# Kernel optimization log

Hardware: AMD Instinct MI355X
Metric: run time of the kernel (lower is better)

Reference implementation:

```python
"""Hybrid decoder residual block (Griffin-style gated parallel merge).

Inputs:  x (BATCH, SEQ, D_MODEL) float32, mem (BATCH, MEM_LEN, D_MODEL) float32, plus parameters.
Output:  (BATCH, SEQ, D_MODEL).

Per layer:
  h = RMSNorm(x)
  one combined input projection h @ w_in, columns partitioned into:
    [A: q | k | v] sliding-window GQA (window 128) with per-head sinks and a shared T5 relative bias
    [B: q,k,v (short causal conv + SiLU) | z | beta | alpha] chunked gated DeltaNet
    [M: q] 4-head cross-attention into the memory tokens
    [gate_A | gate_B | gate_M] per-channel sigmoid merge gates (D_MODEL each)
  y = sum_i sigmoid(gate_i) * (branch_i @ w_br_i);  x = x + y @ w_o
  x = x + SwiGLU(RMSNorm(x))
final RMSNorm.
"""
import math
import jax, jax.numpy as jnp
from jax import lax

D_MODEL = 4096
BATCH = 2
SEQ = 8192
DEPTH = 1

MEM_LEN = 256
A_HEADS = 32
A_KV_HEADS = 4
A_HEAD_DIM = 64
WINDOW = 128
BLOCK = 128
N_BUCKETS = 32
MAX_DISTANCE = 128
B_HEADS = 16
B_DK = 128
B_DV = 128
CONV_W = 4
CHUNK = 64
M_HEADS = 4
M_HEAD_DIM = 128
D_FF = -(-8 * D_MODEL // (3 * 256)) * 256

A_Q = A_HEADS * A_HEAD_DIM
A_KV = A_KV_HEADS * A_HEAD_DIM
B_QK = B_HEADS * B_DK
B_V = B_HEADS * B_DV
B_CONV = 2 * B_QK + B_V
M_Q = M_HEADS * M_HEAD_DIM
IN_SIZES = (A_Q, A_KV, A_KV, B_CONV, B_V, B_HEADS, B_HEADS, M_Q, D_MODEL, D_MODEL, D_MODEL)
N_IN = sum(IN_SIZES)
EPS = 1e-6
NEG = -1e30


def rms_norm(x, g):
    xf = x.astype(jnp.float32)
    y = xf * lax.rsqrt(jnp.mean(xf * xf, axis=-1, keepdims=True) + EPS)
    return (y * g.astype(jnp.float32)).astype(x.dtype)


def l2_norm(x):
    return x * lax.rsqrt(jnp.sum(x * x, axis=-1, keepdims=True) + EPS)


def split_cols(t, sizes):
    out = []
    off = 0
    for n in sizes:
        out.append(t[..., off:off + n])
        off += n
    return out


def t5_bucket(n):
    max_exact = N_BUCKETS // 2
    nf = jnp.maximum(n, 1).astype(jnp.float32)
    large = max_exact + (jnp.log(nf / max_exact) / math.log(MAX_DISTANCE / max_exact)
                         * (N_BUCKETS - max_exact)).astype(jnp.int32)
    large = jnp.minimum(large, N_BUCKETS - 1)
    return jnp.where(n < max_exact, n, large)


def swa_sink_attention(q, k, v, sink, rel_bias):
    bsz, s_len = q.shape[0], q.shape[1]
    nb = s_len // BLOCK
    grp = A_HEADS // A_KV_HEADS
    qb = q.reshape(bsz, nb, BLOCK, A_KV_HEADS, grp, A_HEAD_DIM)
    kb = k.reshape(bsz, nb, BLOCK, A_KV_HEADS, A_HEAD_DIM)
    vb = v.reshape(bsz, nb, BLOCK, A_KV_HEADS, A_HEAD_DIM)

    def with_prev(t):
        prev = jnp.pad(t[:, :-1], ((0, 0), (1, 0), (0, 0), (0, 0), (0, 0)))
        return jnp.concatenate([prev, t], axis=2)

    kw, vw = with_prev(kb), with_prev(vb)
    s = jnp.einsum('bnqhgd,bnkhd->bnhgqk', qb, kw).astype(jnp.float32) * (A_HEAD_DIM ** -0.5)
    qi = jnp.arange(BLOCK)[:, None]
    kj = jnp.arange(2 * BLOCK)[None, :]
    dist = qi + BLOCK - kj
    band = (dist >= 0) & (dist < WINDOW)
    exists = (jnp.arange(nb)[:, None, None] > 0) | (kj >= BLOCK)[None]
    mask = band[None] & exists
    bias = rel_bias[t5_bucket(jnp.maximum(dist, 0))].astype(jnp.float32)
    bias = bias.transpose(2, 0, 1).reshape(A_KV_HEADS, grp, BLOCK, 2 * BLOCK)
    s = jnp.where(mask[None, :, None, None], s + bias, NEG)
    sk = sink.astype(jnp.float32).reshape(A_KV_HEADS, grp)[:, :, None, None]
    m = jnp.maximum(jnp.max(s, axis=-1, keepdims=True), sk)
    p = jnp.exp(s - m)
    p = p / (jnp.sum(p, axis=-1, keepdims=True) + jnp.exp(sk - m))
    o = jnp.einsum('bnhgqk,bnkhd->bnqhgd', p.astype(v.dtype), vw)
    return o.reshape(bsz, s_len, A_Q)


def causal_conv(x, w):
    s_len = x.shape[1]
    xp = jnp.pad(x, ((0, 0), (CONV_W - 1, 0), (0, 0)))
    y = xp[:, 0:s_len] * w[0]
    for i in range(1, CONV_W):
        y = y + xp[:, i:i + s_len] * w[i]
    return y


def gated_delta_rule(q, k, v, g, beta):
    bsz, s_len, nh, dk = q.shape
    dv = v.shape[-1]
    n = s_len // CHUNK

    def chunk(t):
        return t.reshape(bsz, n, CHUNK, nh, -1).transpose(0, 3, 1, 2, 4)

    q, k, v = chunk(q), chunk(k), chunk(v)
    g = g.reshape(bsz, n, CHUNK, nh).transpose(0, 3, 1, 2)
    beta = beta.reshape(bsz, n, CHUNK, nh).transpose(0, 3, 1, 2)
    gc = jnp.cumsum(g, axis=-1)
    tri = jnp.tril(jnp.ones((CHUNK, CHUNK), dtype=bool))
    strict = jnp.tril(jnp.ones((CHUNK, CHUNK), dtype=bool), -1)
    decay = jnp.exp(jnp.where(tri, gc[..., :, None] - gc[..., None, :], -jnp.inf))
    kb = k * beta[..., None]
    a_mat = jnp.where(strict, jnp.einsum('bhncd,bhnsd->bhncs', kb, k) * decay, 0.0)
    rhs = jnp.concatenate([v * beta[..., None], kb * jnp.exp(gc)[..., None]], axis=-1)
    sol = lax.linalg.triangular_solve(a_mat + jnp.eye(CHUNK, dtype=a_mat.dtype), rhs,
                                      left_side=True, lower=True)
    u, w = sol[..., :dv], sol[..., dv:]
    att = jnp.where(tri, jnp.einsum('bhncd,bhnsd->bhncs', q, k) * decay, 0.0)

    def step(state, inp):
        q_c, k_c, u_c, w_c, att_c, gc_c = inp
        v_new = u_c - jnp.einsum('bhck,bhkv->bhcv', w_c, state)
        o_c = (jnp.einsum('bhck,bhkv->bhcv', q_c * jnp.exp(gc_c)[..., None], state)
               + jnp.einsum('bhcs,bhsv->bhcv', att_c, v_new))
        g_last = gc_c[..., -1:]
        state = (state * jnp.exp(g_last)[..., None]
                 + jnp.einsum('bhck,bhcv->bhkv', k_c * jnp.exp(g_last - gc_c)[..., None], v_new))
        return state, o_c

    xs = tuple(jnp.moveaxis(t, 2, 0) for t in (q, k, u, w, att, gc))
    state0 = jnp.zeros((bsz, nh, dk, dv), jnp.float32)
    _, o = lax.scan(step, state0, xs)
    return o.transpose(1, 0, 3, 2, 4).reshape(bsz, s_len, nh, dv)


def setup_inputs(seed: int = 0) -> dict:
    key = jax.random.key(seed)
    ks = jax.random.split(key, 24)
    f32 = jnp.float32

    def nrm(k, shape, fan_in):
        return jax.random.normal(k, shape, f32) * (fan_in ** -0.5)

    def gain(k, shape):
        return 1.0 + 0.02 * jax.random.normal(k, shape, f32)

    dt = jnp.exp(jax.random.uniform(ks[5], (DEPTH, B_HEADS), f32, math.log(1e-3), math.log(0.1)))
    return {
        'x': jax.random.normal(ks[0], (BATCH, SEQ, D_MODEL), f32),
        'mem': jax.random.normal(ks[1], (BATCH, MEM_LEN, D_MODEL), f32),
        'rel_bias': 0.1 * jax.random.normal(ks[2], (N_BUCKETS, A_HEADS), f32),
        'g_mix': gain(ks[3], (DEPTH, D_MODEL)),
        'w_in': nrm(ks[4], (DEPTH, D_MODEL, N_IN), D_MODEL),
        'conv_w': nrm(ks[6], (DEPTH, CONV_W, B_CONV), CONV_W),
        'a_log': jnp.log(jax.random.uniform(ks[7], (DEPTH, B_HEADS), f32, 1.0, 16.0)),
        'dt_bias': dt + jnp.log(-jnp.expm1(-dt)),
        'g_dn_out': gain(ks[8], (DEPTH, B_DV)),
        'sinks': 0.5 * jax.random.normal(ks[9], (DEPTH, A_HEADS), f32),
        'g_mem': gain(ks[10], (DEPTH, D_MODEL)),
        'w_mem_kv': nrm(ks[11], (DEPTH, D_MODEL, 2 * M_Q), D_MODEL),
        'w_br_a': nrm(ks[12], (DEPTH, A_Q, D_MODEL), A_Q),
        'w_br_b': nrm(ks[13], (DEPTH, B_V, D_MODEL), B_V),
        'w_br_m': nrm(ks[14], (DEPTH, M_Q, D_MODEL), M_Q),
        'w_o': nrm(ks[15], (DEPTH, D_MODEL, D_MODEL), D_MODEL),
        'g_ffn': gain(ks[16], (DEPTH, D_MODEL)),
        'w_ffn_in': nrm(ks[17], (DEPTH, D_MODEL, 2 * D_FF), D_MODEL),
        'w_ffn_out': nrm(ks[18], (DEPTH, D_FF, D_MODEL), D_FF),
        'g_final': gain(ks[19], (D_MODEL,)),
    }


def reference(x, mem, rel_bias, g_mix, w_in, conv_w, a_log, dt_bias, g_dn_out, sinks, g_mem,
              w_mem_kv, w_br_a, w_br_b, w_br_m, w_o, g_ffn, w_ffn_in, w_ffn_out, g_final):
    f32 = jnp.float32
    bsz, s_len, _ = x.shape
    for l in range(DEPTH):
        h = rms_norm(x, g_mix[l])
        proj = h @ w_in[l]
        a_q, a_k, a_v, b_qkv, b_z, b_b, b_a, m_q, gt_a, gt_b, gt_m = split_cols(proj, IN_SIZES)

        o_a = swa_sink_attention(a_q.reshape(bsz, s_len, A_HEADS, A_HEAD_DIM),
                                 a_k.reshape(bsz, s_len, A_KV_HEADS, A_HEAD_DIM),
                                 a_v.reshape(bsz, s_len, A_KV_HEADS, A_HEAD_DIM),
                                 sinks[l], rel_bias)

        qkv = jax.nn.silu(causal_conv(b_qkv, conv_w[l])).astype(f32)
        bq, bk, bv = split_cols(qkv, (B_QK, B_QK, B_V))
        bq = l2_norm(bq.reshape(bsz, s_len, B_HEADS, B_DK)) * (B_DK ** -0.5)
        bk = l2_norm(bk.reshape(bsz, s_len, B_HEADS, B_DK))
        bv = bv.reshape(bsz, s_len, B_HEADS, B_DV)
        beta = jax.nn.sigmoid(b_b.astype(f32))
        g = -jnp.exp(a_log[l].astype(f32)) * jax.nn.softplus(b_a.astype(f32) + dt_bias[l].astype(f32))
        o_b = gated_delta_rule(bq, bk, bv, g, beta)
        o_b = rms_norm(o_b, g_dn_out[l]) * jax.nn.silu(b_z.reshape(bsz, s_len, B_HEADS, B_DV).astype(f32))
        o_b = o_b.reshape(bsz, s_len, B_V).astype(x.dtype)

        mk, mv = split_cols(rms_norm(mem, g_mem[l]) @ w_mem_kv[l], (M_Q, M_Q))
        mk = mk.reshape(bsz, MEM_LEN, M_HEADS, M_HEAD_DIM)
        mv = mv.reshape(bsz, MEM_LEN, M_HEADS, M_HEAD_DIM)
        sm = jnp.einsum('bshd,bmhd->bhsm', m_q.reshape(bsz, s_len, M_HEADS, M_HEAD_DIM), mk)
        pm = jax.nn.softmax(sm.astype(f32) * (M_HEAD_DIM ** -0.5), axis=-1).astype(x.dtype)
        o_m = jnp.einsum('bhsm,bmhd->bshd', pm, mv).reshape(bsz, s_len, M_Q)

        y = (jax.nn.sigmoid(gt_a) * (o_a @ w_br_a[l])
             + jax.nn.sigmoid(gt_b) * (o_b @ w_br_b[l])
             + jax.nn.sigmoid(gt_m) * (o_m @ w_br_m[l]))
        x = x + y @ w_o[l]

        gate, up = split_cols(rms_norm(x, g_ffn[l]) @ w_ffn_in[l], (D_FF, D_FF))
        x = x + (jax.nn.silu(gate) * up) @ w_ffn_out[l]
    return rms_norm(x, g_final)
```

## Files before the change

kernel.hip:

```cpp
#include <hip/hip_runtime.h>
#include <cstdio>

#ifndef GEMM_MODE
#define GEMM_MODE 1
#endif
#ifndef MK_ONE_LAUNCH
#define MK_ONE_LAUNCH 1
#endif

#define LAS __attribute__((address_space(3)))
#define GAS __attribute__((address_space(1)))
typedef unsigned short bf16_t;
typedef short bf16x8 __attribute__((ext_vector_type(8)));
typedef float f32x4 __attribute__((ext_vector_type(4)));
typedef float f32x2 __attribute__((ext_vector_type(2)));
typedef unsigned u32x4 __attribute__((ext_vector_type(4)));
typedef unsigned u32x2 __attribute__((ext_vector_type(2)));

constexpr int DM = 4096, BATCH = 2, SEQ = 8192, M = BATCH * SEQ, MEMLEN = 256, MEMROWS = BATCH * MEMLEN;
constexpr int N_IN = 23584, NP_IN = 23808;
constexpr int DFF = 11008, KCAT = 4608;
constexpr int A_HEADS = 32, A_KVH = 4, A_HD = 64, WINDOW = 128;
constexpr int B_HEADS = 16, B_DK = 128;
constexpr int M_HEADS = 4, M_HD = 128;
// ... 159 lines not shown
            PG8_STAGE(PG8_SB(0, 1), b2 + hstepB, voffB);
            PG8_WAIT_V(6); PG8_BAR; PG8_MMA(1, 1, At, B1); PG8_BAR;
            PG8_LDB(B0, 1, 0); PG8_SCHED; PG8_LDA(At, 1, 0); PG8_STAGE(PG8_SA(0, 1), a2 + hstepA, voffA);
            PG8_WAIT_L(8); PG8_BAR; PG8_WAIT_L(0); PG8_MMA(0, 0, At, B0); PG8_BAR; PG8_SCHED;
            PG8_LDB(B1, 1, 1); PG8_STAGE(PG8_SB(1, 0), b3, voffB);
            PG8_BAR; PG8_WAIT_L(0); PG8_MMA(0, 1, At, B1); PG8_BAR;
            PG8_LDA(At, 1, 1); PG8_STAGE(PG8_SA(1, 0), a3, voffA);
            PG8_BAR; PG8_WAIT_L(0); PG8_MMA(1, 0, At, B0); PG8_BAR; PG8_SCHED;
            PG8_STAGE(PG8_SB(1, 1), b3 + hstepB, voffB);
            PG8_WAIT_V(6); PG8_BAR; PG8_MMA(1, 1, At, B1); PG8_BAR;
            }
        }
        if constexpr (ALIGN_EPI) { if (wr == 0) PG8_BAR; }
        E(acc, cur, wr, wc, fr, fq); S.done(cur);
        if (!has_next) break;
#pragma unroll
        for (int a = 0; a < 2; ++a)
#pragma unroll
            for (int b = 0; b < 2; ++b)
#pragma unroll
                for (int m = 0; m < 4; ++m)
#pragma unroll
                    for (int n = 0; n < 2; ++n) acc[a][b][m][n] = (f32x4){0.f, 0.f, 0.f, 0.f};
        cur = nxt; cA = nA; cB = nB; ++ui;
        if constexpr (ALIGN_EPI) { if (wr == 1) PG8_BAR; }
    }
    PG8_WAIT_V(0);
    if constexpr (!ALIGN_EPI) { if (wr == 0) PG8_BAR; }
    PG8_BAR;
#undef PG8_SA
#undef PG8_SB
#undef PG8_STAGE
#undef PG8_LDA
#undef PG8_LDB
#undef PG8_MMA
#undef PG8_WAIT_V
#undef PG8_WAIT_L
#undef PG8_BAR
#undef PG8_SCHED
#undef PG8_ATILE
#undef PG8_BTILE
}

__device__ __forceinline__ size_t gate_frag_off(int g, int pm, int pn, int s, int tid) { return ((((size_t)(g * 64 + pm) * 16 + pn) * 16 + s) * 512 + tid) * 8; }
__device__ __forceinline__ unsigned gate_q4(const f32x4 v) {
    unsigned r = 0;
#pragma unroll
    for (int j = 0; j < 4; ++j) { const float s = __builtin_amdgcn_rcpf(1.0f + __expf(-v[j])); const float q = fminf(fmaxf(s * 255.0f + 0.5f, 1.0f), 255.0f); r |= (unsigned)q << (8 * j); }
    return r;
}
__device__ __forceinline__ float gate_b(unsigned w, int k) { return (float)((w >> (8 * k)) & 0xffu); }
struct EpiInProj {
    static constexpr bool PERM = true, HOOK = false; static constexpr int H1 = -1, H2 = -1;
    bf16_t* acat; bf16_t* kva; bf16_t* bqkv; bf16_t* gates; float* ba; bf16_t* mkv;
    __device__ __forceinline__ void hook(f32x4 (&)[2][2][4][2], const Unit&, int, int, int, int, int) {}
    __device__ __forceinline__ void operator()(const f32x4 (&acc)[2][2][4][2], const Unit& u, int wr, int wc, int fr, int fq) const {
        const int row0 = u.pm * BM + wr * 64 + fr;
        bf16_t* base; int ldc, colt; const int pn = u.pn;
        if (u.sel) { base = mkv; ldc = 1024; colt = pn * 256; }
        else if (pn < 8) { base = acat; ldc = KCAT; colt = pn * 256; }
        else if (pn < 10) { base = kva; ldc = 512; colt = (pn - 8) * 256; }
        else if (pn < 34) { base = bqkv; ldc = 6144; colt = (pn - 10) * 256; }
        else if (pn < 42) { base = acat; ldc = KCAT; colt = 2048 + (pn - 34) * 256; }
        else if (pn < 44) { base = acat; ldc = KCAT; colt = 4096 + (pn - 42) * 256; }
        else if (pn < 92) { base = gates; ldc = 12288; colt = (pn - 44) * 256; }
        else {
            if (wc == 0) {
#pragma unroll
                for (int ai = 0; ai < 2; ++ai)
#pragma unroll
                    for (int m = 0; m < 4; ++m) { float* rowp = ba + (size_t)(row0 + ai * HALF + m * 16) * 32 + 8 * fq;
                        *(f32x4*)(rowp) = acc[ai][0][m][0]; *(f32x4*)(rowp + 4) = acc[ai][0][m][1]; }
            }
            return;
        }
        const int col0 = colt + wc * 32 + 8 * fq; const bool tiled = (base == acat), isgate = (base == gates);
#pragma unroll
        for (int ai = 0; ai < 2; ++ai)
#pragma unroll
            for (int m = 0; m < 4; ++m) { const int r = row0 + ai * HALF + m * 16;
#pragma unroll
                for (int bj = 0; bj < 2; ++bj) { f32x4 v0 = acc[ai][bj][m][0], v1 = acc[ai][bj][m][1];
                    if (isgate) {
                        u32x2 wq; wq.x = gate_q4(v0); wq.y = gate_q4(v1);
                        *(u32x2*)((unsigned char*)base + gate_frag_off((pn - 44) >> 4, u.pm, (pn - 44) & 15, (ai * 4 + m) * 2 + bj, (wr * 4 + wc) * 64 + fq * 16 + fr)) = wq;
                        continue; }
                    u32x4 w; w.x = cvt_pk_bf16(v0[0], v0[1]); w.y = cvt_pk_bf16(v0[2], v0[3]); w.z = cvt_pk_bf16(v1[0], v1[1]); w.w = cvt_pk_bf16(v1[2], v1[3]);
                    bf16_t* p = tiled ? base + tiled_off(r, col0 + bj * HALF, KCAT / 64) : base + (size_t)r * ldc + col0 + bj * HALF;
                    *(u32x4*)p = w; } }
    }
};

struct EpiMerge {
    static constexpr bool PERM = true, HOOK = true; static constexpr int H1 = 32, H2 = 64;
    const bf16_t* gates; bf16_t* y;
    __device__ __forceinline__ void hook(f32x4 (&acc)[2][2][4][2], const Unit& u, int t, int wr, int wc, int fr, int fq) const {
        const int gsel = (t == H1) ? 0 : 1; const int tid_ = (wr * 4 + wc) * 64 + fq * 16 + fr;
        const unsigned char* gpb = (const unsigned char*)gates + gate_frag_off(gsel, u.pm, u.pn, 0, tid_); const unsigned char* gnb = (const unsigned char*)gates + gate_frag_off(gsel + 1, u.pm, u.pn, 0, tid_);
        u32x2 gp[16], gn[16];
#pragma unroll
        for (int sl = 0; sl < 16; ++sl) { gp[sl] = *(const u32x2*)(gpb + (size_t)sl * 4096); gn[sl] = *(const u32x2*)(gnb + (size_t)sl * 4096); }
        asm volatile("" ::: "memory");
#pragma unroll
        for (int sl = 0; sl < 16; ++sl) { const int ai = sl >> 3, m = (sl >> 1) & 3, bj = sl & 1;
#pragma unroll
            for (int n = 0; n < 2; ++n) { const unsigned wp = n ? gp[sl].y : gp[sl].x, wn = n ? gn[sl].y : gn[sl].x;
#pragma unroll
                for (int k = 0; k < 4; ++k) acc[ai][bj][m][n][k] *= gate_b(wp, k) * __builtin_amdgcn_rcpf(gate_b(wn, k)); } }
        asm volatile("" ::: "memory");
    }
    __device__ __forceinline__ void operator()(const f32x4 (&acc)[2][2][4][2], const Unit& u, int wr, int wc, int fr, int fq) const {
        const int row0 = u.pm * BM + wr * 64 + fr, col0 = u.pn * BM + wc * 32 + 8 * fq;
        const unsigned char* gmb = (const unsigned char*)gates + gate_frag_off(2, u.pm, u.pn, 0, (wr * 4 + wc) * 64 + fq * 16 + fr);
        u32x2 gm[16];
#pragma unroll
        for (int sl = 0; sl < 16; ++sl) gm[sl] = *(const u32x2*)(gmb + (size_t)sl * 4096);
        asm volatile("" ::: "memory");
#pragma unroll
        for (int sl = 0; sl < 16; ++sl) { const int ai = sl >> 3, m = (sl >> 1) & 3, bj = sl & 1; const size_t r = (size_t)(row0 + ai * HALF + m * 16); float o[8];
#pragma unroll
            for (int k = 0; k < 4; ++k) { o[k] = acc[ai][bj][m][0][k] * (gate_b(gm[sl].x, k) * (1.0f / 255.0f)); o[4 + k] = acc[ai][bj][m][1][k] * (gate_b(gm[sl].y, k) * (1.0f / 255.0f)); }
            u32x4 w; w.x = cvt_pk_bf16(o[0], o[1]); w.y = cvt_pk_bf16(o[2], o[3]); w.z = cvt_pk_bf16(o[4], o[5]); w.w = cvt_pk_bf16(o[6], o[7]);
            *(u32x4*)(y + tiled_off((int)r, col0 + bj * HALF, DM / 64)) = w; }
    }
};

struct EpiWo {
    static constexpr bool PERM = true, HOOK = false; static constexpr int H1 = -1, H2 = -1;
    const float* xin; bf16_t* x1b; float* part;
    __device__ __forceinline__ void hook(f32x4 (&)[2][2][4][2], const Unit&, int, int, int, int, int) {}
    __device__ __forceinline__ void operator()(const f32x4 (&acc)[2][2][4][2], const Unit& u, int wr, int wc, int fr, int fq) const {
        const int row0 = u.pm * BM + wr * 64 + fr, col0 = u.pn * BM + wc * 32 + 8 * fq;
#pragma unroll
        for (int ai = 0; ai < 2; ++ai) {
#pragma unroll
            for (int mp = 0; mp < 2; ++mp) {
            f32x4 xv[2][2][2];
#pragma unroll
            for (int m2 = 0; m2 < 2; ++m2)
#pragma unroll
                for (int bj = 0; bj < 2; ++bj)
#pragma unroll
                    for (int n = 0; n < 2; ++n) xv[m2][bj][n] = *(const f32x4*)(xin + (size_t)(row0 + ai * HALF + (2 * mp + m2) * 16) * DM + col0 + bj * HALF + n * 4);
            asm volatile("" ::: "memory");
#pragma unroll
            for (int m2 = 0; m2 < 2; ++m2) { const int m = 2 * mp + m2; const int r = row0 + ai * HALF + m * 16; float s = 0.f;
#pragma unroll
                for (int bj = 0; bj < 2; ++bj) { u32x4 wx;
#pragma unroll
                    for (int n = 0; n < 2; ++n) { const f32x4 x1 = xv[m2][bj][n] + acc[ai][bj][m][n];
                        s += (x1[0] * x1[0] + x1[1] * x1[1]) + (x1[2] * x1[2] + x1[3] * x1[3]);
                        wx[2 * n] = cvt_pk_bf16(x1[0], x1[1]); wx[2 * n + 1] = cvt_pk_bf16(x1[2], x1[3]); }
                    *(u32x4*)(x1b + tiled_off(r, col0 + bj * HALF, DM / 64)) = wx; }
                s += __shfl_xor(s, 16); s += __shfl_xor(s, 32);
                if (fq == 0) part[(size_t)(u.pn * 4 + wc) * M + r] = s; }
            asm volatile("" ::: "memory");
            }
        }
    }
};

struct EpiFfnIn {
    static constexpr bool PERM = true, HOOK = false; static constexpr int H1 = -1, H2 = -1;
    bf16_t* hid; const LAS float* rs;
    __device__ __forceinline__ void hook(f32x4 (&)[2][2][4][2], const Unit&, int, int, int, int, int) {}
    __device__ __forceinline__ void operator()(const f32x4 (&acc)[2][2][4][2], const Unit& u, int wr, int wc, int fr, int fq) const {
        const int rl0 = wr * 64 + fr, col0 = u.pn * HALF + wc * 32 + 8 * fq;
#pragma unroll
        for (int ai = 0; ai < 2; ++ai)
#pragma unroll
            for (int m = 0; m < 4; ++m) { const int rl = rl0 + ai * HALF + m * 16; const float sc = rs[rl]; float o[8];
#pragma unroll
                for (int n = 0; n < 2; ++n)
#pragma unroll
                    for (int j = 0; j < 4; ++j) { const float gt = acc[ai][0][m][n][j] * sc, up = acc[ai][1][m][n][j] * sc; o[4 * n + j] = siluf_(gt) * up; }
                u32x4 w; w.x = cvt_pk_bf16(o[0], o[1]); w.y = cvt_pk_bf16(o[2], o[3]); w.z = cvt_pk_bf16(o[4], o[5]); w.w = cvt_pk_bf16(o[6], o[7]);
                *(u32x4*)(hid + tiled_off(u.pm * BM + rl, col0, DFF / 64)) = w;
                asm volatile("" ::: "memory"); }
    }
};
struct RsOrder : StaticOrder {
    const float* part; LAS float* rs; int cur_pm;
    __device__ __forceinline__ void a_ready(const Unit& u) {
        if (u.pm == cur_pm) return;
        cur_pm = u.pm;
        const int tid = threadIdx.x, row = tid >> 1, hf = tid & 1; float s = 0.f;
        const float* p = part + (size_t)(hf * 32) * M + (size_t)u.pm * BM + row;
#pragma unroll 8
        for (int j = 0; j < 32; ++j) s += p[(size_t)j * M];
        s += __shfl_xor(s, 1);
        if (hf == 0) rs[row] = 1.0f / sqrtf(s * (1.0f / DM) + EPS);
        asm volatile("s_waitcnt lgkmcnt(0)" ::: "memory");
    }
};

struct EpiFfnOut {
    static constexpr bool PERM = true, HOOK = false; static constexpr int H1 = -1, H2 = -1;
    bf16_t* x1b; float* part;
    __device__ __forceinline__ void hook(f32x4 (&)[2][2][4][2], const Unit&, int, int, int, int, int) {}
    __device__ __forceinline__ void operator()(const f32x4 (&acc)[2][2][4][2], const Unit& u, int wr, int wc, int fr, int fq) const {
        const int row0 = u.pm * BM + wr * 64 + fr, col0 = u.pn * BM + wc * 32 + 8 * fq;
#pragma unroll
        for (int ai = 0; ai < 2; ++ai) {
// ... 56 lines not shown
__device__ __forceinline__ void xcd_barrier(const XcdBarrier& b) {
    asm volatile("s_waitcnt vmcnt(0)" ::: "memory");
    __syncthreads();
    if (threadIdx.x == 0) {
        unsigned* bar = b.bar;
        __builtin_amdgcn_s_waitcnt(0);
        unsigned nloc = b.st[0], nx = b.st[1];
        if (nloc == 0u) { xcd_barrier_complete(bar, b.x, nloc, nx); b.st[0] = nloc; b.st[1] = nx; }
        const unsigned old = xb_add(&bar[XB_XSUB(b.x)], 1u);
        const unsigned gen = old / nloc;
        if (old + 1u == (gen + 1u) * nloc) {
            __builtin_amdgcn_fence(__ATOMIC_RELEASE, "agent");
            asm volatile("s_waitcnt vmcnt(0)" ::: "memory");
            const unsigned og = xb_add(&bar[XB_TOP], 1u);
            const unsigned tg = og / nx;
            if (og + 1u == (tg + 1u) * nx) xb_add(&bar[XB_TOPGEN], 1u);
            else XB_SPIN(xb_ld(&bar[XB_TOPGEN]) == tg, bar);
            __builtin_amdgcn_fence(__ATOMIC_ACQUIRE, "agent");
            xb_add(&bar[XB_XGEN(b.x)], 1u);
            asm volatile("s_waitcnt vmcnt(0)" ::: "memory");
        } else {
            XB_SPIN(xb_ld(&bar[XB_XGEN(b.x)]) == gen, bar);
            __builtin_amdgcn_fence(__ATOMIC_ACQUIRE, "agent");
            asm volatile("s_waitcnt vmcnt(0)" ::: "memory");
        }
    }
    __syncthreads();
}

struct Args {
    const float *x, *mem, *rel_bias, *g_mix, *w_in, *conv_w, *a_log, *dt_bias, *g_dn_out, *sinks, *g_mem, *w_mem_kv, *w_br_a, *w_br_b, *w_br_m, *w_o, *g_ffn, *w_ffn_in, *w_ffn_out, *g_final;
    float* out; unsigned char* ws; int ph_lo, ph_hi;
};
constexpr int NPHASE = 10;

__device__ __forceinline__ void p0_transpose_item(const float* W, int ldw, int src_col0, int k0, bf16_t* WT, size_t dst_row0, int ldt  , int dst_k0, LAS float* scr, int lane, const float* rowgain = nullptr) {
    if (src_col0 >= 0 && rowgain != nullptr) {
#pragma unroll 8
        for (int i = 0; i < 32; ++i) { const int kk = 2 * i + (lane >> 5); scr[kk * 33 + (lane & 31)] = W[(size_t)(k0 + kk) * ldw + src_col0 + (lane & 31)] * rowgain[k0 + kk]; }
    } else if (src_col0 >= 0) {
#pragma unroll 8
        for (int i = 0; i < 32; ++i) { const int kk = 2 * i + (lane >> 5); scr[kk * 33 + (lane & 31)] = W[(size_t)(k0 + kk) * ldw + src_col0 + (lane & 31)]; }
    } else {
#pragma unroll 8
        for (int i = 0; i < 32; ++i) { const int kk = 2 * i + (lane >> 5); scr[kk * 33 + (lane & 31)] = 0.f; }
    }
    asm volatile("s_waitcnt lgkmcnt(0)" ::: "memory");
    const int c = lane & 7;
#pragma unroll
    for (int j = 0; j < 4; ++j) { const int n = (lane >> 3) + 8 * j; const LAS float* s = scr + (8 * c) * 33 + n;
        u32x4 o; o.x = pk2(s[0 * 33], s[1 * 33]); o.y = pk2(s[2 * 33], s[3 * 33]); o.z = pk2(s[4 * 33], s[5 * 33]); o.w = pk2(s[6 * 33], s[7 * 33]);
        *(u32x4*)(WT + tiled_off((int)dst_row0 + n, dst_k0 + k0 + 8 * c, ldt / 64)) = o; }
    asm volatile("s_waitcnt lgkmcnt(0)" ::: "memory");
}
__device__ __forceinline__ void rms_row_to_bf16(const float* xrow, const float* gain, bf16_t* obase, int row, int lane) {
    const f32x4* xr = (const f32x4*)xrow + lane; const f32x4* gr = (const f32x4*)gain + lane;
    f32x4 v[16]; float s = 0.f;
#pragma unroll
    for (int j = 0; j < 16; ++j) { v[j] = xr[64 * j]; s += (v[j][0] * v[j][0] + v[j][1] * v[j][1]) + (v[j][2] * v[j][2] + v[j][3] * v[j][3]); }
    const float rstd = 1.0f / sqrtf(wave_sum(s) * (1.0f / DM) + EPS);
#pragma unroll
    for (int j = 0; j < 16; ++j) { const f32x4 gv = gr[64 * j]; u32x2 w; w.x = pk2(v[j][0] * rstd * gv[0], v[j][1] * rstd * gv[1]); w.y = pk2(v[j][2] * rstd * gv[2], v[j][3] * rstd * gv[3]);
        *(u32x2*)(obase + tiled_off(row, 4 * lane + 256 * j, DM / 64)) = w; }
}

__device__ __forceinline__ int t5_bucket_dev(int n) {
    if (n < 16) return n;
    const float nf = (float)n;
    int large = 16 + (int)(logf(nf / 16.0f) / 2.0794415416798357f * 16.0f);
    return large < 31 ? large : 31;
}
constexpr int GDN_UNITS = BATCH * B_HEADS * (SEQ / 64);
constexpr int L_QS = 0, L_KS = 17408, L_RT = 34816, L_KDT = 71680, L_AM = 90112, L_TB = 107520, L_G = 116736, L_CW = 117504;
__device__ __forceinline__ f32x4 mfma16(bf16x8 a, bf16x8 b, f32x4 c) { return __builtin_amdgcn_mfma_f32_16x16x32_bf16(a, b, c, 0, 0, 0); }
__device__ __forceinline__ int perm_pos(int t) { const int t32 = t & 31; return (t & 32) + 8 * ((t32 >> 2) & 3) + 4 * (t32 >> 4) + (t32 & 3); }

constexpr int L_DINV = 123648;
struct GdnRaw { u32x4 w[3][4][2]; };
__device__ __forceinline__ void gdn_load_raw(GdnRaw& R, int unit, const bf16_t* bqkv, int tid) {
    const int bh = unit >> 7, n = unit & 127, b = bh >> 4, h = bh & 15, t = tid >> 3, c0 = (tid & 7) * 16;
    const long tok0 = (long)b * SEQ + (long)n * 64;
#pragma unroll
    for (int xi = 0; xi < 3; ++xi)
#pragma unroll
        for (int j = 0; j < 4; ++j) { const int row = t + j - 3;
            if (n * 64 + row >= 0) { const bf16_t* src = bqkv + (size_t)(tok0 + row) * 6144 + xi * 2048 + h * 128 + c0;
                R.w[xi][j][0] = *(const u32x4*)src; R.w[xi][j][1] = *(const u32x4*)(src + 8); }
            else { R.w[xi][j][0] = (u32x4){0u, 0u, 0u, 0u}; R.w[xi][j][1] = (u32x4){0u, 0u, 0u, 0u}; } }
}
__device__ __forceinline__ f32x4 mfma4f(float a, float b, f32x4 c) { return __builtin_amdgcn_mfma_f32_16x16x4f32(a, b, c, 0, 0, 0); }

__device__ __forceinline__ void gdn_local_unit(int unit, const Args& a, LAS unsigned char* lds0, const bf16_t* bqkv, const float* ba,
        bf16_t* GW, bf16_t* GKDT, bf16_t* GATT, float* GL, bf16_t* GQG, bf16_t* GUT, int tid0, int wave) {
    LAS unsigned char* lds = lds0; asm volatile("" : "+v"(lds));
    int tid = tid0; asm volatile("" : "+v"(tid));
    const int lane = tid & 63;
    const int bh = unit >> 7, n = unit & 127, b = bh >> 4, h = bh & 15, fr = lane & 15, fq = lane >> 4;
    const long tok0 = (long)b * SEQ + (long)n * 64;
    LAS float* CW = (LAS float*)(lds + L_CW);
    LAS float* Gs = (LAS float*)(lds + L_G); LAS float* GCs = Gs + 64; LAS float* BTs = Gs + 128;
    const int t = tid >> 3, cg = tid & 7, c0 = cg * 16;
#ifndef GP_A
#define GP_A 1
#define GP_B 1
#define GP_C 1
#define GP_D 1
// ... 452 lines not shown
        ls = ls * alpha + ps; mx = mn;
#pragma unroll
        for (int dt = 0; dt < 4; ++dt)
#pragma unroll
            for (int e = 0; e < 16; ++e) o[dt][e] *= alpha;
#pragma unroll
        for (int d = 0; d < 2; ++d)
#pragma unroll
            for (int s2 = 0; s2 < 2; ++s2) { const bf16x8 pf = pack8(sc[d], 8 * s2);
#pragma unroll
                for (int dt = 0; dt < 4; ++dt) o[dt] = mfma32(*(const LAS bf16x8*)(lds + MA_VT + (32 * dt + r) * 528 + (32 * (2 * grp + d) + 16 * s2) * 2 + hh * 16), pf, o[dt]); }
    }
    const float inv = 1.0f / ls;
#pragma unroll
    for (int dt = 0; dt < 4; ++dt)
#pragma unroll
        for (int g4 = 0; g4 < 4; ++g4) { u32x2 w; w.x = cvt_pk_bf16(o[dt][4 * g4] * inv, o[dt][4 * g4 + 1] * inv); w.y = cvt_pk_bf16(o[dt][4 * g4 + 2] * inv, o[dt][4 * g4 + 3] * inv);
            *(u32x2*)(odst + (qrow - acat) + (dt >> 1) * 8192 + 32 * (dt & 1) + 8 * g4 + 4 * hh) = w; }
    __syncthreads();
}


constexpr int BG_BRA = 128 * 32, BG_BRM = 128 * 8, BG_O = 128 * 64, BG_F1 = (2 * DFF / 32) * 64, BG_F2 = 128 * (DFF / 64);
constexpr int BG_ITEMS = 2 * BG_BRA + BG_BRM + BG_O + BG_F1 + BG_F2;
constexpr int BG_CH = 32;
constexpr int BG_E0 = (2 * BG_BRA + BG_BRM) / BG_CH, BG_E1 = BG_E0 + BG_O / BG_CH, BG_E2 = BG_E1 + BG_F1 / BG_CH, BG_E3 = BG_ITEMS / BG_CH;
static_assert(BG_ITEMS % BG_CH == 0 && (2 * BG_BRA + BG_BRM) % BG_CH == 0 && BG_O % BG_CH == 0 && BG_F1 % BG_CH == 0, "whole chunks per segment");
__device__ __forceinline__ void bg_item(int r, const Args& args, bf16_t* Wbr_t, bf16_t* Wo_t, bf16_t* Wf1_t, bf16_t* Wf2_t, LAS float* scr, int lane) {
    if (r < BG_BRA) { const int kb = r / 128, gd = r % 128; p0_transpose_item(args.w_br_a, DM, gd * 32, kb * 64, Wbr_t, (size_t)gd * 32, KCAT, 0, scr, lane); return; } r -= BG_BRA;
    if (r < BG_BRA) { const int kb = r / 128, gd = r % 128; p0_transpose_item(args.w_br_b, DM, gd * 32, kb * 64, Wbr_t, (size_t)gd * 32, KCAT, 2048, scr, lane); return; } r -= BG_BRA;
    if (r < BG_BRM) { const int kb = r / 128, gd = r % 128; p0_transpose_item(args.w_br_m, DM, gd * 32, kb * 64, Wbr_t, (size_t)gd * 32, KCAT, 4096, scr, lane); return; } r -= BG_BRM;
    if (r < BG_O) { const int kb = r / 128, gd = r % 128; p0_transpose_item(args.w_o, DM, gd * 32, kb * 64, Wo_t, (size_t)gd * 32, DM, 0, scr, lane); return; } r -= BG_O;
    if (r < BG_F1) { const int kb = r / (2 * DFF / 32), gd = r % (2 * DFF / 32), tj = gd / 8, wi = gd % 8;
        const int src = wi < 4 ? tj * 128 + wi * 32 : DFF + tj * 128 + (wi - 4) * 32;
        p0_transpose_item(args.w_ffn_in, 2 * DFF, src, kb * 64, Wf1_t, (size_t)gd * 32, DM, 0, scr, lane, args.g_ffn); return; } r -= BG_F1;
    { const int kb = r / 128, gd = r % 128; p0_transpose_item(args.w_ffn_out, DM, gd * 32, kb * 64, Wf2_t, (size_t)gd * 32, DFF, 0, scr, lane); }
}

__global__ void __launch_bounds__(512, 2) hybrid_fwd(Args args) {
    extern __shared__ __attribute__((aligned(16))) unsigned char lds_raw[];
    LAS unsigned char* lds = (LAS unsigned char*)lds_raw;
    volatile LAS unsigned* MISC = (volatile LAS unsigned*)(lds + MISC_OFF);
    const int tid = threadIdx.x, lane = tid & 63, wave = __builtin_amdgcn_readfirstlane(tid >> 6);
    const int G = gridDim.x, bx = blockIdx.x;
    const int vcu = (G % 8 == 0) ? (bx % 8) * (G / 8) + bx / 8 : bx;
    unsigned char* ws = args.ws;
    unsigned* ctl = (unsigned*)(ws + WS_CTL);
    bf16_t* Win_t = (bf16_t*)(ws + WS_WIN); bf16_t* Wkv_t = (bf16_t*)(ws + WS_WKV); bf16_t* Wbr_t = (bf16_t*)(ws + WS_WBR); bf16_t* Wo_t = (bf16_t*)(ws + WS_WO);
    bf16_t* Wf1_t = (bf16_t*)(ws + WS_WF1); bf16_t* Wf2_t = (bf16_t*)(ws + WS_WF2);
    bf16_t* HB = (bf16_t*)(ws + WS_H); bf16_t* ACAT = (bf16_t*)(ws + WS_ACAT); bf16_t* KVA = (bf16_t*)(ws + WS_KVA); bf16_t* BQKV = (bf16_t*)(ws + WS_BQKV);
    bf16_t* GATES = (bf16_t*)(ws + WS_GATES); float* BA = (float*)(ws + WS_BA); bf16_t* MEMN = (bf16_t*)(ws + WS_MEMN); bf16_t* MKV = (bf16_t*)(ws + WS_MKV);
    float* PART1 = (float*)(ws + WS_PART1); float* PART2 = (float*)(ws + WS_PART2); bf16_t* HID = (bf16_t*)(ws + WS_HID);
    bf16_t* YB = HB;
    bf16_t* X1B = (bf16_t*)(ws + WS_ACAT);
    bf16_t* GWp = (bf16_t*)(ws + WS_GW); bf16_t* GKDTp = (bf16_t*)(ws + WS_GKDT); bf16_t* GATTp = (bf16_t*)(ws + WS_GATT); float* GLp = (float*)(ws + WS_GL);
    bf16_t* GQGp = (bf16_t*)(ws + WS_GQG); bf16_t* GUTp = (bf16_t*)(ws + WS_GUT); bf16_t* GSTp = (bf16_t*)(ws + WS_GST); bf16_t* GVTp = (bf16_t*)(ws + WS_GVT);

    for (int u = tid; u < (LDS_BYTES - RS_OFF) / 4; u += 512) ((LAS unsigned*)(lds + RS_OFF))[u] = 0u;
    __syncthreads();
    XcdBarrier bar; bar.bar = ctl + CW_BAR; bar.x = 0; bar.st = nullptr;
    if (MK_ONE_LAUNCH) bar = xcd_barrier_post(ctl + CW_BAR, MISC + 8);
    const int lo = args.ph_lo, hi = args.ph_hi;
#ifndef DISABLE_MASK
#define DISABLE_MASK 0
#endif
#define IN(k) (lo <= (k) && (k) < hi && !((DISABLE_MASK >> (k)) & 1))
#ifndef REPEAT_MASK
#define REPEAT_MASK 0
#endif
#define REP(k) for (int _rep = 0; _rep < 1 + ((REPEAT_MASK >> (k)) & 1); ++_rep)
#define ODST_OF(k) ((_rep < ((REPEAT_MASK >> (k)) & 1)) ? (bf16_t*)args.out : ACAT)
#define SEAM(k) do { if (IN(k) && IN((k) + 1)) xcd_barrier(bar); } while (0)
#define AT_LD(p) __hip_atomic_load((p), __ATOMIC_RELAXED, __HIP_MEMORY_SCOPE_AGENT)
#define BG_WORK(need, steal_k) do { \
    LAS int* _qs = (LAS int*)(lds + DEC_OFF + 1024); \
    __syncthreads(); \
    if ((steal_k) >= 0 && tid == 0) (void)__hip_atomic_fetch_add(ctl + CW_DONE + 64 * ((steal_k) < 0 ? 0 : (steal_k)), 1u, __ATOMIC_RELAXED, __HIP_MEMORY_SCOPE_AGENT); \
    for (;;) { \
        if (tid == 0) { const unsigned _hd = AT_LD(ctl + CW_BGHEAD); bool _go = _hd < (unsigned)(need); \
            if (!_go && (steal_k) >= 0 && _hd < (unsigned)BG_E3) _go = AT_LD(ctl + CW_DONE + 64 * ((steal_k) < 0 ? 0 : (steal_k))) < (unsigned)G; \
            _qs[0] = _go ? (int)__hip_atomic_fetch_add(ctl + CW_BGHEAD, 1u, __ATOMIC_RELAXED, __HIP_MEMORY_SCOPE_AGENT) : -1; } \
        __syncthreads(); const int _c = _qs[0]; __syncthreads(); \
        if (_c < 0 || _c >= BG_E3) break; \
        for (int _q = 0; _q < BG_CH / 8; ++_q) bg_item(_c * BG_CH + _q * 8 + wave, args, Wbr_t, Wo_t, Wf1_t, Wf2_t, (LAS float*)(lds + wave * 16384), lane); \
    } } while (0)

    if (IN(0)) REP(0) {
        LAS float* scr = (LAS float*)(lds + wave * 16384);
        const int gw = vcu * 8 + wave, NGW = G * 8;
        constexpr int I_IN = (NP_IN / 32) * 64, I_KV = 32 * 64;
        constexpr int NITEMS = I_IN + I_KV;
        for (int it = gw; it < NITEMS; it += NGW) {
            int r = it;
            if (r < I_IN) { const int kb = r / (NP_IN / 32), gd = r % (NP_IN / 32), n0 = gd * 32;
                const int src = n0 < 10752 ? n0 : (n0 < 23552 ? n0 + 32 : (n0 < 23584 ? n0 - 23552 + 10752 : -1));
                p0_transpose_item(args.w_in, N_IN, src, kb * 64, Win_t, (size_t)n0, DM, 0, scr, lane); continue; } r -= I_IN;
            { const int kb = r / 32, gd = r % 32; p0_transpose_item(args.w_mem_kv, 1024, gd * 32, kb * 64, Wkv_t, (size_t)gd * 32, DM, 0, scr, lane); }
        }
        for (int m = gw; m < M; m += NGW) rms_row_to_bf16(args.x + (size_t)m * DM, args.g_mix, HB, m, lane);
        for (int m = gw; m < MEMROWS; m += NGW) rms_row_to_bf16(args.mem + (size_t)m * DM, args.g_mem, MEMN, m, lane);
    }
    SEAM(0);

    if (IN(1)) REP(1) {
        pg8::Gemm g{HB, Win_t, MEMN, Wkv_t, DM};
        pg8::StaticOrder S; S.init(M, NP_IN, G, bx, 8, 4);
        pg8::EpiInProj E{ACAT, KVA, BQKV, GATES, BA, MKV};
        pg8::gemm_phase<pg8::EpiInProj, pg8::StaticOrder, true, GEMM_MODE>(lds, g, S, E);
        BG_WORK(0, -1);
    }
    SEAM(1);

    if (IN(2)) REP(2) {
        const int per = GDN_UNITS / G, u0 = bx * per;
        { const int h = (u0 >> 7) & 15;
          if (tid < 384) { const int idx = tid * 4, xi = idx >> 9, j = (idx >> 7) & 3, c = idx & 127;
              *(LAS f32x4*)((LAS float*)(lds + L_CW) + idx) = *(const f32x4*)(args.conv_w + (size_t)j * 6144 + xi * 2048 + h * 128 + c); } }
        for (int i = 0; i < per; ++i) { int u = u0 + i; asm volatile("" : "+s"(u));
            gdn_local_unit(u, args, lds, BQKV, BA, GWp, GKDTp, GATTp, GLp, GQGp, GUTp, tid, wave); }
        BG_WORK(0, -1);
    }
    SEAM(2);

    if (IN(3)) REP(3) {
        bf16_t* ODST = ODST_OF(3);
        if (bx < 128) {
            const int j = bx >> 3; gdn_scan((bx & 7) * 4 + (j >> 2), j & 3, lds, GWp, GKDTp, GUTp, GLp, GSTp, GVTp, tid, lane, wave);
        }
        {   LAS int* qslot = (LAS int*)(lds + DEC_OFF + 1024);
            for (;;) {
                if (tid == 0) *qslot = (int)__hip_atomic_fetch_add(ctl + CW_QUEUE + 256 * _rep, 1u, __ATOMIC_RELAXED, __HIP_MEMORY_SCOPE_AGENT);
                __syncthreads();
                const int u = *qslot;
                __syncthreads();
                if (u >= 512) break;
                swa_unit(u, args, lds, ACAT, ODST, KVA, tid, lane, wave);
            }
            for (;;) {
                if (tid == 0) *qslot = (int)__hip_atomic_fetch_add(ctl + CW_QUEUE + 64 + 256 * _rep, 1u, __ATOMIC_RELAXED, __HIP_MEMORY_SCOPE_AGENT);
                __syncthreads();
                const int u = *qslot;
                __syncthreads();
                if (u >= 256) break;
                mem_unit(u, lds, ACAT, ODST, MKV, tid, lane, wave);
            }
        }
        BG_WORK(0, 3);
    }
    SEAM(3);

    if (IN(4)) REP(4) {
        bf16_t* ODST = ODST_OF(4);
        { const int per = GDN_UNITS / G; gdn_out_units(bx * per, per, args, lds, ACAT, ODST, GQGp, GATTp, GSTp, GVTp, tid, lane, wave); }
        BG_WORK(BG_E0, -1);
    }
    SEAM(4);

    if (IN(5)) REP(5) {
        pg8::Gemm g{ACAT, Wbr_t, ACAT, Wbr_t, KCAT};
        pg8::StaticOrder S; S.init(M, DM, G, bx);
        pg8::EpiMerge E{GATES, YB};
        pg8::gemm_phase<pg8::EpiMerge, pg8::StaticOrder, true, GEMM_MODE>(lds, g, S, E);
        BG_WORK(BG_E1, -1);
    }
    SEAM(5);

    if (IN(6)) REP(6) {
        pg8::Gemm g{YB, Wo_t, YB, Wo_t, DM};
        pg8::StaticOrder S; S.init(M, DM, G, bx);
        pg8::EpiWo E{args.x, X1B, PART1};
        pg8::gemm_phase<pg8::EpiWo, pg8::StaticOrder, true, GEMM_MODE>(lds, g, S, E);
        BG_WORK(BG_E2, -1);
    }
    SEAM(6);

    if (IN(7)) REP(7) {
        pg8::Gemm g{X1B, Wf1_t, X1B, Wf1_t, DM};
        pg8::RsOrder S; S.init(M, 2 * DFF, G, bx); S.part = PART1; S.rs = (LAS float*)(lds + RS_OFF); S.cur_pm = -1;
        pg8::EpiFfnIn E{HID, (const LAS float*)(lds + RS_OFF)};
        pg8::gemm_phase<pg8::EpiFfnIn, pg8::RsOrder, true, GEMM_MODE>(lds, g, S, E);
        BG_WORK(BG_E3, -1);
    }
    SEAM(7);

    if (IN(8)) REP(8) {
        pg8::Gemm g{HID, Wf2_t, HID, Wf2_t, DFF};
        pg8::StaticOrder S; S.init(M, DM, G, bx);
        pg8::EpiFfnOut E{X1B, PART2};
        pg8::gemm_phase<pg8::EpiFfnOut, pg8::StaticOrder, true, GEMM_MODE>(lds, g, S, E);
    }
    SEAM(8);

    if (IN(9)) REP(9) {
        const int gw = vcu * 8 + wave, NGW = G * 8;
        for (int m = gw; m < M; m += NGW) {
            const float ss = wave_sum(PART2[(size_t)lane * M + m]);
            const float rstd = __builtin_amdgcn_rsqf(ss * (1.0f / DM) + EPS);
            const u32x4* xr = (const u32x4*)(X1B + (size_t)(m >> 7) * (DM / 64) * 8192 + (size_t)(m & 127) * 64 + (size_t)(lane >> 3) * 8192) + (lane & 7);
            f32x4* orow = (f32x4*)(args.out + (size_t)m * DM) + 2 * lane; const f32x4* gr = (const f32x4*)args.g_final + 2 * lane;
            u32x4 v[8];
#pragma unroll
            for (int j = 0; j < 8; ++j) v[j] = xr[(size_t)j * 8 * 8192 / 8];
#pragma unroll
            for (int j = 0; j < 8; ++j) { const f32x4 a = {bflo(v[j].x), bfhi(v[j].x), bflo(v[j].y), bfhi(v[j].y)}, b = {bflo(v[j].z), bfhi(v[j].z), bflo(v[j].w), bfhi(v[j].w)};
                orow[128 * j] = a * rstd * gr[128 * j]; orow[128 * j + 1] = b * rstd * gr[128 * j + 1]; }
        }
    }
#undef IN
#undef SEAM
}

extern "C" void kernel_launch(void* const* d_in, const int* in_sizes, int n_in, void* d_out, int out_size, void* d_ws, size_t ws_size, hipStream_t stream) {
    static int grid = 0;
    if (grid == 0) {
        if (n_in != 20 || in_sizes[0] != M * DM || out_size != M * DM || ws_size < WS_END) {
            fprintf(stderr, "kernel_launch: unexpected shapes (n_in %d, in0 %d, out %d, ws %zu < %zu): nothing launched\n", n_in, n_in > 0 ? in_sizes[0] : -1, out_size, ws_size, (size_t)WS_END); grid = -1; return; }
        if (hipFuncSetAttribute((const void*)hybrid_fwd, hipFuncAttributeMaxDynamicSharedMemorySize, LDS_BYTES) != hipSuccess) { fprintf(stderr, "kernel_launch: hipFuncSetAttribute failed\n"); grid = -1; return; }
        int per_cu = 0;
        if (hipOccupancyMaxActiveBlocksPerMultiprocessor(&per_cu, (const void*)hybrid_fwd, 512, LDS_BYTES) != hipSuccess || per_cu < 1)
            fprintf(stderr, "kernel_launch: note: occupancy query reports %d workgroups per CU\n", per_cu);
        (void)hipGetLastError();
        grid = 256;
    }
// ... 18 lines not shown
```

Baseline: 7.784 ms.

## Fold RMSNorm gain into w_in and apply row rstd in in-proj epilogue

Phase 0 no longer writes a normalized bf16 copy of x. It writes the raw x as tiled bf16 plus a per-row rstd, and folds the g_mix gain into the transposed w_in weights. The in-projection epilogue scales accumulators by the rstd, which a new order class loads into LDS per row tile. The w_o epilogue now reads the bf16 x copy instead of fp32 x, halving that residual read. The residual now carries bf16 rounding of x instead of fp32, and the workspace aliasing of XB and RSTD0 must not collide with other buffers.

```diff
diff --git a/kernel.hip b/kernel.hip
--- a/kernel.hip
+++ b/kernel.hip
@@ -235,10 +235,15 @@
 __device__ __forceinline__ float gate_b(unsigned w, int k) { return (float)((w >> (8 * k)) & 0xffu); }
 struct EpiInProj {
     static constexpr bool PERM = true, HOOK = false; static constexpr int H1 = -1, H2 = -1;
-    bf16_t* acat; bf16_t* kva; bf16_t* bqkv; bf16_t* gates; float* ba; bf16_t* mkv;
+    bf16_t* acat; bf16_t* kva; bf16_t* bqkv; bf16_t* gates; float* ba; bf16_t* mkv; const LAS float* rstd;
     __device__ __forceinline__ void hook(f32x4 (&)[2][2][4][2], const Unit&, int, int, int, int, int) {}
     __device__ __forceinline__ void operator()(const f32x4 (&acc)[2][2][4][2], const Unit& u, int wr, int wc, int fr, int fq) const {
         const int row0 = u.pm * BM + wr * 64 + fr;
+        float rs[2][4];
+#pragma unroll
+        for (int ai = 0; ai < 2; ++ai)
+#pragma unroll
+            for (int m = 0; m < 4; ++m) rs[ai][m] = u.sel ? 1.0f : rstd[wr * 64 + fr + ai * HALF + m * 16];
         bf16_t* base; int ldc, colt; const int pn = u.pn;
         if (u.sel) { base = mkv; ldc = 1024; colt = pn * 256; }
         else if (pn < 8) { base = acat; ldc = KCAT; colt = pn * 256; }
@@ -253,7 +258,7 @@
                 for (int ai = 0; ai < 2; ++ai)
 #pragma unroll
                     for (int m = 0; m < 4; ++m) { float* rowp = ba + (size_t)(row0 + ai * HALF + m * 16) * 32 + 8 * fq;
-                        *(f32x4*)(rowp) = acc[ai][0][m][0]; *(f32x4*)(rowp + 4) = acc[ai][0][m][1]; }
+                        *(f32x4*)(rowp) = acc[ai][0][m][0] * rs[ai][m]; *(f32x4*)(rowp + 4) = acc[ai][0][m][1] * rs[ai][m]; }
             }
             return;
         }
@@ -263,7 +268,7 @@
 #pragma unroll
             for (int m = 0; m < 4; ++m) { const int r = row0 + ai * HALF + m * 16;
 #pragma unroll
-                for (int bj = 0; bj < 2; ++bj) { f32x4 v0 = acc[ai][bj][m][0], v1 = acc[ai][bj][m][1];
+                for (int bj = 0; bj < 2; ++bj) { f32x4 v0 = acc[ai][bj][m][0] * rs[ai][m], v1 = acc[ai][bj][m][1] * rs[ai][m];
                     if (isgate) {
                         u32x2 wq; wq.x = gate_q4(v0); wq.y = gate_q4(v1);
                         *(u32x2*)((unsigned char*)base + gate_frag_off((pn - 44) >> 4, u.pm, (pn - 44) & 15, (ai * 4 + m) * 2 + bj, (wr * 4 + wc) * 64 + fq * 16 + fr)) = wq;
@@ -308,30 +313,39 @@
     }
 };
 
+struct RsOrder1 : StaticOrder {
+    const float* rstd0; LAS float* rs; int cur_pm;
+    __device__ __forceinline__ void a_ready(const Unit& u) {
+        if (u.sel || u.pm == cur_pm) return;
+        cur_pm = u.pm;
+        const int tid = threadIdx.x;
+        if (tid < 256) rs[tid] = rstd0[(size_t)u.pm * BM + tid];
+        asm volatile("s_waitcnt vmcnt(0) lgkmcnt(0)" ::: "memory");
+    }
+};
+
 struct EpiWo {
     static constexpr bool PERM = true, HOOK = false; static constexpr int H1 = -1, H2 = -1;
-    const float* xin; bf16_t* x1b; float* part;
+    const bf16_t* xb; bf16_t* x1b; float* part;
     __device__ __forceinline__ void hook(f32x4 (&)[2][2][4][2], const Unit&, int, int, int, int, int) {}
     __device__ __forceinline__ void operator()(const f32x4 (&acc)[2][2][4][2], const Unit& u, int wr, int wc, int fr, int fq) const {
         const int row0 = u.pm * BM + wr * 64 + fr, col0 = u.pn * BM + wc * 32 + 8 * fq;
 #pragma unroll
         for (int ai = 0; ai < 2; ++ai) {
-#pragma unroll
-            for (int mp = 0; mp < 2; ++mp) {
-            f32x4 xv[2][2][2];
-#pragma unroll
-            for (int m2 = 0; m2 < 2; ++m2)
-#pragma unroll
-                for (int bj = 0; bj < 2; ++bj)
-#pragma unroll
-                    for (int n = 0; n < 2; ++n) xv[m2][bj][n] = *(const f32x4*)(xin + (size_t)(row0 + ai * HALF + (2 * mp + m2) * 16) * DM + col0 + bj * HALF + n * 4);
+            {
+            u32x4 xv[4][2];
+#pragma unroll
+            for (int m2 = 0; m2 < 4; ++m2)
+#pragma unroll
+                for (int bj = 0; bj < 2; ++bj) xv[m2][bj] = *(const u32x4*)(xb + tiled_off(row0 + ai * HALF + m2 * 16, col0 + bj * HALF, DM / 64));
             asm volatile("" ::: "memory");
 #pragma unroll
-            for (int m2 = 0; m2 < 2; ++m2) { const int m = 2 * mp + m2; const int r = row0 + ai * HALF + m * 16; float s = 0.f;
+            for (int m2 = 0; m2 < 4; ++m2) { const int m = m2; const int r = row0 + ai * HALF + m * 16; float s = 0.f;
 #pragma unroll
                 for (int bj = 0; bj < 2; ++bj) { u32x4 wx;
 #pragma unroll
-                    for (int n = 0; n < 2; ++n) { const f32x4 x1 = xv[m2][bj][n] + acc[ai][bj][m][n];
+                    for (int n = 0; n < 2; ++n) { const unsigned w0 = xv[m2][bj][2 * n], w1 = xv[m2][bj][2 * n + 1];
+                        const f32x4 xr = {bflo(w0), bfhi(w0), bflo(w1), bfhi(w1)}; const f32x4 x1 = xr + acc[ai][bj][m][n];
                         s += (x1[0] * x1[0] + x1[1] * x1[1]) + (x1[2] * x1[2] + x1[3] * x1[3]);
                         wx[2 * n] = cvt_pk_bf16(x1[0], x1[1]); wx[2 * n + 1] = cvt_pk_bf16(x1[2], x1[3]); }
                     *(u32x4*)(x1b + tiled_off(r, col0 + bj * HALF, DM / 64)) = wx; }
@@ -494,6 +508,17 @@
         u32x4 o; o.x = pk2(s[0 * 33], s[1 * 33]); o.y = pk2(s[2 * 33], s[3 * 33]); o.z = pk2(s[4 * 33], s[5 * 33]); o.w = pk2(s[6 * 33], s[7 * 33]);
         *(u32x4*)(WT + tiled_off((int)dst_row0 + n, dst_k0 + k0 + 8 * c, ldt / 64)) = o; }
     asm volatile("s_waitcnt lgkmcnt(0)" ::: "memory");
+}
+__device__ __forceinline__ void raw_row_to_bf16(const float* xrow, bf16_t* obase, float* rstd_out, int row, int lane) {
+    const f32x4* xr = (const f32x4*)xrow + lane;
+    f32x4 v[16]; float s = 0.f;
+#pragma unroll
+    for (int j = 0; j < 16; ++j) { v[j] = xr[64 * j]; s += (v[j][0] * v[j][0] + v[j][1] * v[j][1]) + (v[j][2] * v[j][2] + v[j][3] * v[j][3]); }
+    const float rstd = 1.0f / sqrtf(wave_sum(s) * (1.0f / DM) + EPS);
+    if (lane == 0) rstd_out[row] = rstd;
+#pragma unroll
+    for (int j = 0; j < 16; ++j) { u32x2 w; w.x = pk2(v[j][0], v[j][1]); w.y = pk2(v[j][2], v[j][3]);
+        *(u32x2*)(obase + tiled_off(row, 4 * lane + 256 * j, DM / 64)) = w; }
 }
 __device__ __forceinline__ void rms_row_to_bf16(const float* xrow, const float* gain, bf16_t* obase, int row, int lane) {
     const f32x4* xr = (const f32x4*)xrow + lane; const f32x4* gr = (const f32x4*)gain + lane;
@@ -1052,6 +1077,8 @@
     bf16_t* GATES = (bf16_t*)(ws + WS_GATES); float* BA = (float*)(ws + WS_BA); bf16_t* MEMN = (bf16_t*)(ws + WS_MEMN); bf16_t* MKV = (bf16_t*)(ws + WS_MKV);
     float* PART1 = (float*)(ws + WS_PART1); float* PART2 = (float*)(ws + WS_PART2); bf16_t* HID = (bf16_t*)(ws + WS_HID);
     bf16_t* YB = HB;
+    bf16_t* XB = (bf16_t*)(ws + WS_GATES + 192 * MiB);
+    float* RSTD0 = (float*)(ws + WS_PART2);
     bf16_t* X1B = (bf16_t*)(ws + WS_ACAT);
     bf16_t* GWp = (bf16_t*)(ws + WS_GW); bf16_t* GKDTp = (bf16_t*)(ws + WS_GKDT); bf16_t* GATTp = (bf16_t*)(ws + WS_GATT); float* GLp = (float*)(ws + WS_GL);
     bf16_t* GQGp = (bf16_t*)(ws + WS_GQG); bf16_t* GUTp = (bf16_t*)(ws + WS_GUT); bf16_t* GSTp = (bf16_t*)(ws + WS_GST); bf16_t* GVTp = (bf16_t*)(ws + WS_GVT);
@@ -1094,19 +1121,19 @@
             int r = it;
             if (r < I_IN) { const int kb = r / (NP_IN / 32), gd = r % (NP_IN / 32), n0 = gd * 32;
                 const int src = n0 < 10752 ? n0 : (n0 < 23552 ? n0 + 32 : (n0 < 23584 ? n0 - 23552 + 10752 : -1));
-                p0_transpose_item(args.w_in, N_IN, src, kb * 64, Win_t, (size_t)n0, DM, 0, scr, lane); continue; } r -= I_IN;
+                p0_transpose_item(args.w_in, N_IN, src, kb * 64, Win_t, (size_t)n0, DM, 0, scr, lane, args.g_mix); continue; } r -= I_IN;
             { const int kb = r / 32, gd = r % 32; p0_transpose_item(args.w_mem_kv, 1024, gd * 32, kb * 64, Wkv_t, (size_t)gd * 32, DM, 0, scr, lane); }
         }
-        for (int m = gw; m < M; m += NGW) rms_row_to_bf16(args.x + (size_t)m * DM, args.g_mix, HB, m, lane);
+        for (int m = gw; m < M; m += NGW) raw_row_to_bf16(args.x + (size_t)m * DM, XB, RSTD0, m, lane);
         for (int m = gw; m < MEMROWS; m += NGW) rms_row_to_bf16(args.mem + (size_t)m * DM, args.g_mem, MEMN, m, lane);
     }
     SEAM(0);
 
     if (IN(1)) REP(1) {
-        pg8::Gemm g{HB, Win_t, MEMN, Wkv_t, DM};
-        pg8::StaticOrder S; S.init(M, NP_IN, G, bx, 8, 4);
-        pg8::EpiInProj E{ACAT, KVA, BQKV, GATES, BA, MKV};
-        pg8::gemm_phase<pg8::EpiInProj, pg8::StaticOrder, true, GEMM_MODE>(lds, g, S, E);
+        pg8::Gemm g{XB, Win_t, MEMN, Wkv_t, DM};
+        pg8::RsOrder1 S; S.init(M, NP_IN, G, bx, 8, 4); S.rstd0 = RSTD0; S.rs = (LAS float*)(lds + RS_OFF); S.cur_pm = -1;
+        pg8::EpiInProj E{ACAT, KVA, BQKV, GATES, BA, MKV, (const LAS float*)(lds + RS_OFF)};
+        pg8::gemm_phase<pg8::EpiInProj, pg8::RsOrder1, true, GEMM_MODE>(lds, g, S, E);
         BG_WORK(0, -1);
     }
     SEAM(1);
@@ -1168,7 +1195,7 @@
     if (IN(6)) REP(6) {
         pg8::Gemm g{YB, Wo_t, YB, Wo_t, DM};
         pg8::StaticOrder S; S.init(M, DM, G, bx);
-        pg8::EpiWo E{args.x, X1B, PART1};
+        pg8::EpiWo E{XB, X1B, PART1};
         pg8::gemm_phase<pg8::EpiWo, pg8::StaticOrder, true, GEMM_MODE>(lds, g, S, E);
         BG_WORK(BG_E2, -1);
     }
```

Result: no change. 7.764 ms (-0.3%).
